# Kernel optimization log

Measured on AMD Instinct MI355X. Metric: run time of the kernel, lower is better.

Reference implementation:

```python
import math
import jax
import jax.numpy as jnp
from jax import lax

D_MODEL = 1024
BATCH = 32
SEQ = 2048
DEPTH = 1
DEC_BATCH = 8
DEC_SEQ = 16
PAST_LEN = 4096

CHUNK = 64
Q_BLOCK = 128
DIFF_HEADS = 8
DIFF_HEAD_DIM = 64
DIFF_V_DIM = 2 * DIFF_HEAD_DIM
MLA_HEADS = 16
MLA_NOPE_DIM = 64
MLA_ROPE_DIM = 32
MLA_V_DIM = 64
MLA_Q_LORA = 256
MLA_KV_LORA = 256
D_FF = 4 * D_MODEL
NUM_BUCKETS = 32
MAX_DISTANCE = 128
ROPE_THETA = 10000.0
EPS = 1e-6
NEG_INF = -1e30

DIFF_QK_W = DIFF_HEADS * 2 * DIFF_HEAD_DIM
DIFF_V_W = DIFF_HEADS * DIFF_V_DIM
IN_COLS = 2 * DIFF_QK_W + DIFF_V_W + MLA_Q_LORA + MLA_KV_LORA + MLA_ROPE_DIM + 2 * D_MODEL


def _in_splits():
    sizes = (DIFF_QK_W, DIFF_QK_W, DIFF_V_W, MLA_Q_LORA, MLA_KV_LORA, MLA_ROPE_DIM, D_MODEL, D_MODEL)
    out, acc = [], 0
    for s in sizes[:-1]:
        acc += s
        out.append(acc)
    return tuple(out)


def _rmsnorm(x, g):
    xf = x.astype(jnp.float32)
    y = xf * lax.rsqrt(jnp.mean(xf * xf, axis=-1, keepdims=True) + EPS) * g.astype(jnp.float32)
    return y.astype(x.dtype)


def _rope(x, pos):
    r = x.shape[-1]
    half = r // 2
    inv = jnp.power(ROPE_THETA, -jnp.arange(half, dtype=jnp.float32) * 2.0 / r)
    ang = pos.astype(jnp.float32)[:, None] * inv[None, :]
    ang = ang.reshape((ang.shape[0],) + (1,) * (x.ndim - 3) + (half,))
    cos, sin = jnp.cos(ang), jnp.sin(ang)
    xf = x.astype(jnp.float32)
    x1, x2 = xf[..., :half], xf[..., half:]
    return jnp.concatenate([x1 * cos - x2 * sin, x2 * cos + x1 * sin], axis=-1).astype(x.dtype)


def _t5_bias(q_pos, k_pos, table):
    rel = k_pos[None, :] - q_pos[:, None]
    half = NUM_BUCKETS // 2
    max_exact = half // 2
    n = jnp.abs(rel)
    nf = jnp.maximum(n, max_exact).astype(jnp.float32)
    large = max_exact + (jnp.log(nf / max_exact) / math.log(MAX_DISTANCE / max_exact)
                         * (half - max_exact)).astype(jnp.int32)
    large = jnp.minimum(large, half - 1)
    bucket = jnp.where(rel > 0, half, 0) + jnp.where(n < max_exact, n, large)
    return jnp.transpose(table[bucket].astype(jnp.float32), (2, 0, 1))


def _chunk_mask(q_pos, k_pos):
    return (k_pos // CHUNK)[None, :] <= (q_pos // CHUNK)[:, None]


def _sweep_queries(fn, qs, q_pos):
    t = q_pos.shape[0]
    if t <= Q_BLOCK:
        return fn(*qs, q_pos)
    nb = t // Q_BLOCK

    def to_blocks(a):
        return jnp.moveaxis(a.reshape((a.shape[0], nb, Q_BLOCK) + a.shape[2:]), 1, 0)

    out = lax.map(lambda args: fn(*args[0], args[1]),
                  (tuple(to_blocks(a) for a in qs), q_pos.reshape(nb, Q_BLOCK)))
    out = jnp.moveaxis(out, 0, 1)
    return out.reshape((out.shape[0], t) + out.shape[3:])


def _diff_attention(q, k_all, v_all, q_pos, k_pos, rel_bias, lam, subln, lambda_init):
    b, kl = k_all.shape[0], k_all.shape[1]
    k = k_all.reshape(b, kl, DIFF_HEADS, 2, DIFF_HEAD_DIM)
    scale = DIFF_HEAD_DIM ** -0.5

    def block(qb, qp):
        s = jnp.einsum('bqhnd,bkhnd->bnhqk', qb, k).astype(jnp.float32) * scale
        s = s + _t5_bias(qp, k_pos, rel_bias)[None, None]
        s = jnp.where(_chunk_mask(qp, k_pos)[None, None, None], s, NEG_INF)
        p = jax.nn.softmax(s, axis=-1)
        a = (p[:, 0] - lam * p[:, 1]).astype(v_all.dtype)
        return jnp.einsum('bhqk,bkhe->bqhe', a, v_all)

    o = _sweep_queries(block, (q,), q_pos)
    return _rmsnorm(o, subln) * (1.0 - lambda_init)


def _mla_attention(q_lat, q_rope, ckv_all, kr_all, q_pos, k_pos):
    scale = (MLA_NOPE_DIM + MLA_ROPE_DIM) ** -0.5

    def block(ql, qr, qp):
        s = (jnp.einsum('bqhc,bkc->bhqk', ql, ckv_all)
             + jnp.einsum('bqhr,bkr->bhqk', qr, kr_all)).astype(jnp.float32) * scale
        s = jnp.where(_chunk_mask(qp, k_pos)[None, None], s, NEG_INF)
        p = jax.nn.softmax(s, axis=-1).astype(ckv_all.dtype)
        return jnp.einsum('bhqk,bkc->bqhc', p, ckv_all)

    return _sweep_queries(block, (q_lat, q_rope), q_pos)


def _layer(x, q_pos, k_pos, past, layer_idx, rel_bias, norm_mix, w_in, lam_q1, lam_k1, lam_q2, lam_k2,
           diff_subln, mla_q_norm, mla_w_uq, mla_kv_norm, mla_w_uk, mla_w_uv, w_o_diff, w_o_mla, w_out,
           norm_mlp, w_up, w_down):
    b, t, _ = x.shape
    h = _rmsnorm(x, norm_mix)
    z = jnp.einsum('btd,dc->btc', h, w_in)
    q_d, k_d, v_d, c_q, c_kv, k_r, g_d, g_m = jnp.split(z, _in_splits(), axis=-1)

    k_new = k_d.reshape(b, t, DIFF_HEADS, 2 * DIFF_HEAD_DIM)
    v_new = v_d.reshape(b, t, DIFF_HEADS, DIFF_V_DIM)
    ckv_new = _rmsnorm(c_kv, mla_kv_norm)
    kr_new = _rope(k_r, q_pos)
    if past is None:
        k_all, v_all, ckv_all, kr_all = k_new, v_new, ckv_new, kr_new
    else:
        k_all = jnp.concatenate([past[0], k_new], axis=1)
        v_all = jnp.concatenate([past[1], v_new], axis=1)
        ckv_all = jnp.concatenate([past[2], ckv_new], axis=1)
        kr_all = jnp.concatenate([past[3], kr_new], axis=1)

    lambda_init = 0.8 - 0.6 * math.exp(-0.3 * layer_idx)
    lam = (jnp.exp(jnp.sum(lam_q1.astype(jnp.float32) * lam_k1.astype(jnp.float32)))
           - jnp.exp(jnp.sum(lam_q2.astype(jnp.float32) * lam_k2.astype(jnp.float32))) + lambda_init)
    q = q_d.reshape(b, t, DIFF_HEADS, 2, DIFF_HEAD_DIM)
    diff_out = _diff_attention(q, k_all, v_all, q_pos, k_pos, rel_bias, lam, diff_subln, lambda_init)

    cq = _rmsnorm(c_q, mla_q_norm)
    qm = jnp.einsum('btc,chd->bthd', cq, mla_w_uq)
    q_nope, q_rope = qm[..., :MLA_NOPE_DIM], _rope(qm[..., MLA_NOPE_DIM:], q_pos)
    q_lat = jnp.einsum('bthd,chd->bthc', q_nope, mla_w_uk)
    o_lat = _mla_attention(q_lat, q_rope, ckv_all, kr_all, q_pos, k_pos)
    mla_out = jnp.einsum('bthc,chd->bthd', o_lat, mla_w_uv)

    o_d = jnp.einsum('bthe,hed->btd', diff_out, w_o_diff)
    o_m = jnp.einsum('bthe,hed->btd', mla_out, w_o_mla)
    merged = jax.nn.sigmoid(g_d) * o_d + jax.nn.sigmoid(g_m) * o_m
    x = x + jnp.einsum('btd,de->bte', merged, w_out)

    u = jax.nn.relu(jnp.einsum('btd,df->btf', _rmsnorm(x, norm_mlp), w_up))
    x = x + jnp.einsum('btf,fd->btd', u * u, w_down)
    return x, (k_new, v_new, ckv_new, kr_new)


def setup_inputs(seed: int = 0) -> dict:
    key = jax.random.key(seed)
    ks = jax.random.split(key, 32)

    def nrm(k, shape, scale):
        return jax.random.normal(k, shape, dtype=jnp.float32) * scale

    def gain(k, shape):
        return 1.0 + nrm(k, shape, 0.05)

    L = DEPTH
    return {
        'x_prompt': nrm(ks[0], (BATCH, SEQ, D_MODEL), 1.0),
        'x_sample': nrm(ks[1], (DEC_BATCH, DEC_SEQ, D_MODEL), 1.0),
        'cache_diff_k': nrm(ks[2], (L, DEC_BATCH, PAST_LEN, DIFF_HEADS, 2 * DIFF_HEAD_DIM), 1.0),
        'cache_diff_v': nrm(ks[3], (L, DEC_BATCH, PAST_LEN, DIFF_HEADS, DIFF_V_DIM), 1.0),
        'cache_mla_ckv': nrm(ks[4], (L, DEC_BATCH, PAST_LEN, MLA_KV_LORA), 1.0),
        'cache_mla_krope': nrm(ks[5], (L, DEC_BATCH, PAST_LEN, MLA_ROPE_DIM), 1.0),
        'rel_bias': nrm(ks[6], (NUM_BUCKETS, DIFF_HEADS), 0.5),
        'norm_mix': gain(ks[7], (L, D_MODEL)),
        'w_in': nrm(ks[8], (L, D_MODEL, IN_COLS), D_MODEL ** -0.5),
        'lam_q1': nrm(ks[9], (L, DIFF_HEAD_DIM), 0.1),
        'lam_k1': nrm(ks[10], (L, DIFF_HEAD_DIM), 0.1),
        'lam_q2': nrm(ks[11], (L, DIFF_HEAD_DIM), 0.1),
        'lam_k2': nrm(ks[12], (L, DIFF_HEAD_DIM), 0.1),
        'diff_subln': gain(ks[13], (L, DIFF_V_DIM)),
        'mla_q_norm': gain(ks[14], (L, MLA_Q_LORA)),
        'mla_w_uq': nrm(ks[15], (L, MLA_Q_LORA, MLA_HEADS, MLA_NOPE_DIM + MLA_ROPE_DIM), MLA_Q_LORA ** -0.5),
        'mla_kv_norm': gain(ks[16], (L, MLA_KV_LORA)),
        'mla_w_uk': nrm(ks[17], (L, MLA_KV_LORA, MLA_HEADS, MLA_NOPE_DIM), MLA_KV_LORA ** -0.5),
        'mla_w_uv': nrm(ks[18], (L, MLA_KV_LORA, MLA_HEADS, MLA_V_DIM), MLA_KV_LORA ** -0.5),
        'w_o_diff': nrm(ks[19], (L, DIFF_HEADS, DIFF_V_DIM, D_MODEL), DIFF_V_W ** -0.5),
        'w_o_mla': nrm(ks[20], (L, MLA_HEADS, MLA_V_DIM, D_MODEL), (MLA_HEADS * MLA_V_DIM) ** -0.5),
        'w_out': nrm(ks[21], (L, D_MODEL, D_MODEL), D_MODEL ** -0.5),
        'norm_mlp': gain(ks[22], (L, D_MODEL)),
        'w_up': nrm(ks[23], (L, D_MODEL, D_FF), D_MODEL ** -0.5),
        'w_down': nrm(ks[24], (L, D_FF, D_MODEL), D_FF ** -0.5),
        'norm_final': gain(ks[25], (D_MODEL,)),
    }


def reference(x_prompt, x_sample, cache_diff_k, cache_diff_v, cache_mla_ckv, cache_mla_krope, rel_bias,
              norm_mix, w_in, lam_q1, lam_k1, lam_q2, lam_k2, diff_subln, mla_q_norm, mla_w_uq, mla_kv_norm,
              mla_w_uk, mla_w_uv, w_o_diff, w_o_mla, w_out, norm_mlp, w_up, w_down, norm_final):
    past_len = cache_diff_k.shape[2]
    pos_p = jnp.arange(x_prompt.shape[1], dtype=jnp.int32)
    pos_s = past_len + jnp.arange(x_sample.shape[1], dtype=jnp.int32)
    kpos_s = jnp.arange(past_len + x_sample.shape[1], dtype=jnp.int32)

    xp, xs = x_prompt, x_sample
    rows_p, rows_s = [], []
    for l in range(DEPTH):
        lw = (norm_mix[l], w_in[l], lam_q1[l], lam_k1[l], lam_q2[l], lam_k2[l], diff_subln[l], mla_q_norm[l],
              mla_w_uq[l], mla_kv_norm[l], mla_w_uk[l], mla_w_uv[l], w_o_diff[l], w_o_mla[l], w_out[l],
              norm_mlp[l], w_up[l], w_down[l])
        xp, rp = _layer(xp, pos_p, pos_p, None, l, rel_bias, *lw)
        past = (cache_diff_k[l], cache_diff_v[l], cache_mla_ckv[l], cache_mla_krope[l])
        xs, rs = _layer(xs, pos_s, kpos_s, past, l, rel_bias, *lw)
        rows_p.append(rp)
        rows_s.append(rs)

    y_prompt = _rmsnorm(xp, norm_final)
    y_sample = _rmsnorm(xs, norm_final)
    new_diff_k_prompt = jnp.stack([r[0] for r in rows_p])
    new_diff_v_prompt = jnp.stack([r[1] for r in rows_p])
    new_mla_ckv_prompt = jnp.stack([r[2] for r in rows_p])
    new_mla_krope_prompt = jnp.stack([r[3] for r in rows_p])
    new_diff_k_sample = jnp.stack([r[0] for r in rows_s])
    new_diff_v_sample = jnp.stack([r[1] for r in rows_s])
    new_mla_ckv_sample = jnp.stack([r[2] for r in rows_s])
    new_mla_krope_sample = jnp.stack([r[3] for r in rows_s])
    return (y_prompt, y_sample, new_diff_k_prompt, new_diff_v_prompt, new_mla_ckv_prompt, new_mla_krope_prompt,
            new_diff_k_sample, new_diff_v_sample, new_mla_ckv_sample, new_mla_krope_sample)
```

## Files before the change

### kernel.hip

```cpp
#include <hip/hip_runtime.h>
#include <hip/hip_cooperative_groups.h>
#include <cstdio>
#include <cstdint>
namespace cg = cooperative_groups;
namespace pg8 {
#define PG8_LAS __attribute__((address_space(3)))
typedef unsigned short bf16_t;
typedef short bf16x8 __attribute__((ext_vector_type(8)));
typedef float f32x4 __attribute__((ext_vector_type(4)));
typedef unsigned u32x4 __attribute__((ext_vector_type(4)));
constexpr int BM = 256, BK = 64, HALF = 128, HTB = HALF * BK * 2  , STAGE_BYTES = 8 * HTB, NXCD = 8, WGM = 8;

__host__ __device__ __forceinline__ int lds_byte(int r, int c) { const int st = (r >> 4) * 2 + (c >> 5), rr = r & 15, cc = c & 31, ob = rr * 64 + cc * 2; return st * 1024 + (ob ^ (((ob >> 9) & 1) << 5)); }
__host__ __device__ __forceinline__ void stage_rc(int b, int& R, int& C) { const int st = b / 1024, sb = b % 1024, swz = sb ^ (((sb >> 9) & 1) << 5); R = (st >> 1) * 16 + swz / 64; C = (st & 1) * 32 + (swz % 64) / 2; }
__host__ __device__ __forceinline__ int perm32(int rho) { const int n = rho >> 4, i = rho & 15; return 8 * (i >> 2) + 4 * n + (i & 3); }

struct Unit { int pm, pn; };
struct Gemm { const bf16_t* A; const bf16_t* Bt; int M, N, K; };

struct StaticOrder {
    int nM, nN, nwg, G, c;
    __host__ __device__ void init(int M, int N, int G_, int c_) { nM = M / BM; nN = N / BM; nwg = nM * nN; G = G_; c = c_; }
    __host__ __device__ bool next(int i, Unit& u) const {
        const long L = (long)i * G + c; if (L >= nwg) return false;
// ... 54 lines not shown
        PG8_STAGE(PG8_SB(1, 0), cB + kstep, voffB); PG8_STAGE(PG8_SA(1, 0), cA + kstep, voffA); PG8_STAGE(PG8_SB(1, 1), cB + hstep + kstep, voffB);
        PG8_WAIT_V(6); PG8_BAR;
    } else {
        PG8_STAGE(PG8_SB(0, 0), cB, voffB); PG8_STAGE(PG8_SA(0, 0), cA, voffA); PG8_STAGE(PG8_SB(0, 1), cB + hstep, voffB); PG8_STAGE(PG8_SA(0, 1), cA + hstep, voffA);
        if (wr == 1) PG8_BAR;
        PG8_WAIT_V(4); PG8_BAR;
        PG8_STAGE(PG8_SB(1, 0), cB + kstep, voffB); PG8_STAGE(PG8_SA(1, 0), cA + kstep, voffA); PG8_STAGE(PG8_SB(1, 1), cB + hstep + kstep, voffB);
        PG8_WAIT_V(6); PG8_BAR;
    }
    for (;;) {
        const bool has_next = S.next(ui + 1, nxt);
        const char* nA = has_next ? (const char*)g.A + (size_t)nxt.pm * tstep : cA; const char* nB = has_next ? (const char*)g.Bt + (size_t)nxt.pn * tstep : cB;
        for (int t = 0; t < nt; t += 2) {
            const bool last = (t == nt - 2);
            const char* a1 = cA + (size_t)(t + 1) * kstep;
            const char* a2 = last ? nA : cA + (size_t)(t + 2) * kstep; const char* b2 = last ? nB : cB + (size_t)(t + 2) * kstep;
            const char* a3 = a2 + kstep; const char* b3 = b2 + kstep;
            if (last && has_next) S.a_ready(nxt);
            if constexpr (SP2) {
            PG8_LDB(B0, 0, 0); PG8_LDB(B1, 0, 1); PG8_SCHED; PG8_LDA(At, 0, 0); PG8_STAGE(PG8_SA(1, 1), a1 + hstep, voffA);
            PG8_WAIT_V(8); PG8_WAIT_L(0); PG8_BAR; PG8_MMA(0, 0, At, B0); PG8_MMA(0, 1, At, B1); PG8_BAR; PG8_SCHED;
            PG8_LDA(At, 0, 1); PG8_STAGE(PG8_SB(0, 0), b2, voffB); PG8_STAGE(PG8_SB(0, 1), b2 + hstep, voffB); PG8_STAGE(PG8_SA(0, 0), a2, voffA);
            PG8_WAIT_V(8); PG8_WAIT_L(0); PG8_BAR; PG8_MMA(1, 0, At, B0); PG8_MMA(1, 1, At, B1); PG8_BAR; PG8_SCHED;
            PG8_LDB(B0, 1, 0); PG8_LDB(B1, 1, 1); PG8_SCHED; PG8_LDA(At, 1, 0); PG8_STAGE(PG8_SA(0, 1), a2 + hstep, voffA);
            PG8_WAIT_V(8); PG8_WAIT_L(0); PG8_BAR; PG8_MMA(0, 0, At, B0); PG8_MMA(0, 1, At, B1); PG8_BAR; PG8_SCHED;
            PG8_LDA(At, 1, 1); PG8_STAGE(PG8_SB(1, 0), b3, voffB); PG8_STAGE(PG8_SB(1, 1), b3 + hstep, voffB); PG8_STAGE(PG8_SA(1, 0), a3, voffA);
            PG8_WAIT_V(8); PG8_WAIT_L(0); PG8_BAR; PG8_MMA(1, 0, At, B0); PG8_MMA(1, 1, At, B1); PG8_BAR; PG8_SCHED;
            } else {
            PG8_LDB(B0, 0, 0); PG8_SCHED; PG8_LDA(At, 0, 0); PG8_STAGE(PG8_SA(1, 1), a1 + hstep, voffA);
            PG8_WAIT_L(8); PG8_BAR; PG8_WAIT_L(0); PG8_MMA(0, 0, At, B0); PG8_BAR; PG8_SCHED;
            PG8_LDB(B1, 0, 1); PG8_STAGE(PG8_SB(0, 0), b2, voffB);
            PG8_BAR; PG8_WAIT_L(0); PG8_MMA(0, 1, At, B1); PG8_BAR;
            PG8_LDA(At, 0, 1); PG8_STAGE(PG8_SA(0, 0), a2, voffA);
            PG8_BAR; PG8_WAIT_L(0); PG8_MMA(1, 0, At, B0); PG8_BAR; PG8_SCHED;
            PG8_STAGE(PG8_SB(0, 1), b2 + hstep, voffB);
            PG8_WAIT_V(6); PG8_BAR; PG8_MMA(1, 1, At, B1); PG8_BAR;
            PG8_LDB(B0, 1, 0); PG8_SCHED; PG8_LDA(At, 1, 0); PG8_STAGE(PG8_SA(0, 1), a2 + hstep, voffA);
            PG8_WAIT_L(8); PG8_BAR; PG8_WAIT_L(0); PG8_MMA(0, 0, At, B0); PG8_BAR; PG8_SCHED;
            PG8_LDB(B1, 1, 1); PG8_STAGE(PG8_SB(1, 0), b3, voffB);
            PG8_BAR; PG8_WAIT_L(0); PG8_MMA(0, 1, At, B1); PG8_BAR;
            PG8_LDA(At, 1, 1); PG8_STAGE(PG8_SA(1, 0), a3, voffA);
            PG8_BAR; PG8_WAIT_L(0); PG8_MMA(1, 0, At, B0); PG8_BAR; PG8_SCHED;
            PG8_STAGE(PG8_SB(1, 1), b3 + hstep, voffB);
            PG8_WAIT_V(6); PG8_BAR; PG8_MMA(1, 1, At, B1); PG8_BAR;
            }
        }
        if constexpr (ALIGN_EPI) { if (wr == 0) PG8_BAR; }
        if constexpr (!Epi::AFTER_DRAIN) { E(acc, cur, wr, wc, fr, fq); S.done(cur); }
        if (!has_next) break;
#pragma unroll
        for (int a = 0; a < 2; ++a)
#pragma unroll
            for (int b = 0; b < 2; ++b)
#pragma unroll
                for (int m = 0; m < 4; ++m)
#pragma unroll
                    for (int n = 0; n < 2; ++n) acc[a][b][m][n] = (f32x4){0.f, 0.f, 0.f, 0.f};
        cur = nxt; cA = nA; cB = nB; ++ui;
        if constexpr (ALIGN_EPI) { if (wr == 1) PG8_BAR; }
    }
    PG8_WAIT_V(0);
    if constexpr (!ALIGN_EPI) { if (wr == 0) PG8_BAR; }
    PG8_BAR;
    if constexpr (Epi::AFTER_DRAIN) { E.fused(acc, cur, wr, wc, fr, fq, lds, wid, lane); S.done(cur); }
#undef PG8_SA
#undef PG8_SB
#undef PG8_STAGE
#undef PG8_LDA
#undef PG8_LDB
#undef PG8_MMA
#undef PG8_WAIT_V
#undef PG8_WAIT_L
#undef PG8_BAR
#undef PG8_SCHED
}
}

#define LAS __attribute__((address_space(3)))
typedef unsigned short bf16;
typedef float f32x4 __attribute__((ext_vector_type(4)));
typedef float f32x2 __attribute__((ext_vector_type(2)));
typedef float f32x16 __attribute__((ext_vector_type(16)));
typedef short bf16x8 __attribute__((ext_vector_type(8)));
typedef short s16x4 __attribute__((ext_vector_type(4)));
typedef unsigned u32x4 __attribute__((ext_vector_type(4)));
typedef unsigned u32x2 __attribute__((ext_vector_type(2)));

constexpr int DM = 1024, NB = 32, TS = 2048, SB = 8, ST = 16, PAST = 4096;
constexpr int NPG = 2;
constexpr int RG = NB * TS / NPG;
constexpr int GBATCH = NB / NPG;
constexpr int NGRP = NPG + 1;
constexpr int NIN = 5888;
constexpr float LOG2E = 1.4426950408889634f;
constexpr float EPSN = 1e-6f;
constexpr int NSPLIT = 4;
constexpr int CACHE_ROWS = SB * PAST;

constexpr size_t O_YP = 0, O_YS = 67108864, O_KDP = 67239936, O_VDP = 134348800, O_CKVP = 201457664, O_KRP = 218234880,
                 O_KDS = 220332032, O_VDS = 220463104, O_CKVS = 220594176, O_KRS = 220626944;
constexpr size_t MiB = 1u << 20;
constexpr size_t WS_TAB = 0;
constexpr size_t WS_ROPE = 8192;
constexpr size_t WS_WIN = 1 * MiB;
constexpr size_t WS_WUQ = WS_WIN + (size_t)NIN * 1024 * 2;
constexpr size_t WS_WUKV = WS_WUQ + 1536 * 256 * 2;
constexpr size_t WS_WOD = WS_WUKV + 2048 * 256 * 2;
constexpr size_t WS_WOM = WS_WOD + 2 * MiB;
constexpr size_t WS_WOUT = WS_WOM + 2 * MiB;
constexpr size_t WS_WUP = WS_WOUT + 2 * MiB;
constexpr size_t WS_WDN = WS_WUP + 8 * MiB;
constexpr size_t WS_WEND = WS_WDN + 8 * MiB;
constexpr size_t WS_SAMP = 37 * MiB;
constexpr size_t WS_PART = 44 * MiB;
constexpr size_t WS_PO_D = WS_PART, WS_PO_M = WS_PART + 8 * MiB, WS_PM = WS_PART + 12 * MiB, WS_PL = WS_PM + 131072;
constexpr size_t WS_PROMPT = 58 * MiB;
constexpr size_t GRP_BYTES_PER_ROW = 27712;
constexpr size_t WS_NEED = WS_PROMPT + (size_t)RG * GRP_BYTES_PER_ROW;
static_assert(WS_WEND <= WS_SAMP && WS_SAMP + 256 * GRP_BYTES_PER_ROW <= WS_PART && WS_PL + 131072 <= WS_PROMPT, "ws map");
constexpr size_t C_KDC = 0, C_VDC = 64 * MiB, C_KNC = 128 * MiB, C_VMC = 192 * MiB, C_CKVC = 256 * MiB, C_KRC = 272 * MiB;

struct Args { const float* in[26]; float* out; unsigned char* ws; int pad0, pad1; };

struct Grp {
    const float* x; float* y; float* okd; float* ovd; float* ockv; float* okr;
    int nvalid, ntiles, sample;
    bf16 *QD, *KD, *VD, *QN, *U, *XN, *QR, *KN, *VM, *GD, *GM, *DO, *MO, *CQ, *CKV, *KR; float* ZS;
};
__device__ __forceinline__ Grp make_grp(const Args& a, int g) {
    Grp G; unsigned char* base; size_t RC;
    if (g == 0) {
        G.x = a.in[1]; G.y = a.out + O_YS; G.okd = a.out + O_KDS; G.ovd = a.out + O_VDS; G.ockv = a.out + O_CKVS; G.okr = a.out + O_KRS;
        G.nvalid = SB * ST; G.ntiles = 1; G.sample = 1; base = a.ws + WS_SAMP; RC = 256;
    } else {
        const size_t r0 = (size_t)(g - 1) * RG;
        G.x = a.in[0] + r0 * 1024; G.y = a.out + O_YP + r0 * 1024; G.okd = a.out + O_KDP + r0 * 1024; G.ovd = a.out + O_VDP + r0 * 1024;
        G.ockv = a.out + O_CKVP + r0 * 256; G.okr = a.out + O_KRP + r0 * 32;
        G.nvalid = RG; G.ntiles = RG / 256; G.sample = 0; base = a.ws + WS_PROMPT; RC = RG;
    }
    G.QD = (bf16*)(base); G.KD = (bf16*)(base + RC * 2048); G.VD = (bf16*)(base + RC * 4096); G.QN = (bf16*)(base + RC * 6144); G.U = (bf16*)base;
    G.XN = (bf16*)(base + RC * 8192); G.QR = (bf16*)(base + RC * 10240); G.KN = (bf16*)(base + RC * 11264); G.VM = (bf16*)(base + RC * 13312);
    G.GD = (bf16*)(base + RC * 15360); G.GM = (bf16*)(base + RC * 17408); G.DO = (bf16*)(base + RC * 19456); G.MO = (bf16*)(base + RC * 21504);
    G.ZS = (float*)(base + RC * 23552); G.CQ = (bf16*)(base + RC * 26624); G.CKV = (bf16*)(base + RC * 27136); G.KR = (bf16*)(base + RC * 27648);
    return G;
}

template <int M> __device__ __forceinline__ float swz_xor(float v) { return __int_as_float(__builtin_amdgcn_ds_swizzle(__float_as_int(v), 0x1F | (M << 10))); }
__device__ __forceinline__ float half_sum32(float v) { v += swz_xor<1>(v); v += swz_xor<2>(v); v += swz_xor<4>(v); v += swz_xor<8>(v); v += swz_xor<16>(v); return v; }
__device__ __forceinline__ float wave_sum(float v) {
    v = half_sum32(v);
    auto rr = __builtin_amdgcn_permlane32_swap(__float_as_uint(v), __float_as_uint(v), false, false);
    return __uint_as_float(rr[0]) + __uint_as_float(rr[1]);
}
__device__ __forceinline__ unsigned f2bf(float f) { unsigned u = __builtin_bit_cast(unsigned, f); return (u + 0x7fffu + ((u >> 16) & 1u)) >> 16; }
__device__ __forceinline__ unsigned pk2(float lo, float hi) { return f2bf(lo) | (f2bf(hi) << 16); }
__device__ __forceinline__ float bflo(unsigned w) { return __builtin_bit_cast(float, w << 16); }
__device__ __forceinline__ float bfhi(unsigned w) { return __builtin_bit_cast(float, w & 0xffff0000u); }
__device__ __forceinline__ void st_bf4(bf16* p, f32x4 v) { u32x2 w; w.x = pk2(v[0], v[1]); w.y = pk2(v[2], v[3]); *(u32x2*)p = w; }
__device__ __forceinline__ f32x4 ld_bf4(const bf16* p) { const u32x2 w = *(const u32x2*)p; return (f32x4){bflo(w.x), bfhi(w.x), bflo(w.y), bfhi(w.y)}; }
__device__ __forceinline__ float sigm(float x) { return 1.f / (1.f + __expf(-x)); }

#define EPI_LOOP(BODY) \
    _Pragma("unroll") for (int ai = 0; ai < 2; ++ai) _Pragma("unroll") for (int m = 0; m < 4; ++m) { const int row = u.pm * 256 + ai * 128 + wr * 64 + m * 16 + fr; const size_t rw = (size_t)row; (void)rw; \
    _Pragma("unroll") for (int bj = 0; bj < 2; ++bj) _Pragma("unroll") for (int n = 0; n < 2; ++n) { const int cl = bj * 128 + wc * 32 + n * 16 + 4 * fq; const f32x4 v = acc[ai][bj][m][n]; BODY } }

typedef const f32x4 (&AccRef)[2][2][4][2];

struct EpiIn {
    static constexpr bool PERM = false, AFTER_DRAIN = false;
    bf16 *QD, *KD, *VD, *GD, *GM; float *ZS, *okd, *ovd; int nvalid; float qs;
    __device__ __forceinline__ void operator()(AccRef acc, const pg8::Unit& u, int wr, int wc, int fr, int fq) const {
        const int t = u.pn;
        if (t < 4) { const int c0 = t * 256; EPI_LOOP( st_bf4(QD + rw * 1024 + c0 + cl, v * qs); ) }
        else if (t < 8) { const int c0 = (t - 4) * 256; EPI_LOOP( st_bf4(KD + rw * 1024 + c0 + cl, v); if (row < nvalid) *(f32x4*)(okd + rw * 1024 + c0 + cl) = v; ) }
        else if (t < 12) { const int c0 = (t - 8) * 256; EPI_LOOP( st_bf4(VD + rw * 1024 + c0 + cl, v); if (row < nvalid) *(f32x4*)(ovd + rw * 1024 + c0 + cl) = v; ) }
        else if (t < 15) { const int c0 = (t - 12) * 256; EPI_LOOP( *(f32x4*)(ZS + rw * 768 + c0 + cl) = v; ) }
        else if (t < 19) { const int c0 = (t - 15) * 256; EPI_LOOP( st_bf4(GD + rw * 1024 + c0 + cl, ((f32x4){sigm(v[0]), sigm(v[1]), sigm(v[2]), sigm(v[3])})); ) }
        else { const int c0 = (t - 19) * 256; EPI_LOOP( st_bf4(GM + rw * 1024 + c0 + cl, ((f32x4){sigm(v[0]), sigm(v[1]), sigm(v[2]), sigm(v[3])})); ) }
    }
};
struct EpiQ {
    static constexpr bool PERM = false, AFTER_DRAIN = false;
    bf16 *QN, *QR; const float* rope; int sample; float qs;
    __device__ __forceinline__ void operator()(AccRef acc, const pg8::Unit& u, int wr, int wc, int fr, int fq) const {
        const int t = u.pn;
        if (t < 4) { const int c0 = t * 256; EPI_LOOP( st_bf4(QN + rw * 1024 + c0 + cl, v * qs); ) }
        else {
            const int c0 = (t - 4) * 256;
#pragma unroll
            for (int ai = 0; ai < 2; ++ai)
#pragma unroll
                for (int m = 0; m < 4; ++m) {
                    const int row = u.pm * 256 + ai * 128 + wr * 64 + m * 16 + fr;
                    const int pos = sample ? (PAST + (row & (ST - 1))) : (row & (TS - 1));
                    const f32x4 cs0 = *(const f32x4*)(rope + (size_t)pos * 32 + 8 * fq), cs1 = *(const f32x4*)(rope + (size_t)pos * 32 + 8 * fq + 4);
#pragma unroll
                    for (int bj = 0; bj < 2; ++bj) {
                        const f32x4 x1 = acc[ai][bj][m][0], x2 = acc[ai][bj][m][1];
                        f32x4 o1, o2;
                        o1[0] = x1[0] * cs0[0] - x2[0] * cs0[1]; o2[0] = x2[0] * cs0[0] + x1[0] * cs0[1];
                        o1[1] = x1[1] * cs0[2] - x2[1] * cs0[3]; o2[1] = x2[1] * cs0[2] + x1[1] * cs0[3];
                        o1[2] = x1[2] * cs1[0] - x2[2] * cs1[1]; o2[2] = x2[2] * cs1[0] + x1[2] * cs1[1];
                        o1[3] = x1[3] * cs1[2] - x2[3] * cs1[3]; o2[3] = x2[3] * cs1[2] + x1[3] * cs1[3];
                        bf16* p = QR + (size_t)row * 512 + c0 + bj * 128 + wc * 32 + 4 * fq;
                        st_bf4(p, o1 * qs); st_bf4(p + 16, o2 * qs);
                    }
                }
        }
    }
};
struct EpiKV {
    static constexpr bool PERM = false, AFTER_DRAIN = false;
    bf16 *KN, *VM;
    __device__ __forceinline__ void operator()(AccRef acc, const pg8::Unit& u, int wr, int wc, int fr, int fq) const {
        const int t = u.pn; bf16* O = t < 4 ? KN : VM; const int c0 = (t & 3) * 256;
        EPI_LOOP( st_bf4(O + rw * 1024 + c0 + cl, v); )
    }
};
struct EpiM1 {
    static constexpr bool PERM = false, AFTER_DRAIN = false;
    const bf16* Gt; bf16* MG;
    __device__ __forceinline__ void operator()(AccRef acc, const pg8::Unit& u, int wr, int wc, int fr, int fq) const {
        const int c0 = u.pn * 256;
        EPI_LOOP( const f32x4 g = ld_bf4(Gt + rw * 1024 + c0 + cl); st_bf4(MG + rw * 1024 + c0 + cl, g * v); )
    }
};
struct EpiM2 {
    static constexpr bool PERM = false, AFTER_DRAIN = false;
    const bf16* Gt; bf16* MG;
    __device__ __forceinline__ void operator()(AccRef acc, const pg8::Unit& u, int wr, int wc, int fr, int fq) const {
        const int c0 = u.pn * 256;
        EPI_LOOP( const f32x4 g = ld_bf4(Gt + rw * 1024 + c0 + cl); const f32x4 o = ld_bf4(MG + rw * 1024 + c0 + cl); st_bf4(MG + rw * 1024 + c0 + cl, o + g * v); )
    }
};
struct EpiOut {
    static constexpr bool PERM = false, AFTER_DRAIN = false;
    const float* x; float* y; int nvalid;
    __device__ __forceinline__ void operator()(AccRef acc, const pg8::Unit& u, int wr, int wc, int fr, int fq) const {
        const int c0 = u.pn * 256;
        EPI_LOOP( if (row < nvalid) { const f32x4 b = *(const f32x4*)(x + rw * 1024 + c0 + cl); *(f32x4*)(y + rw * 1024 + c0 + cl) = b + v; } )
    }
};
struct EpiUp {
    static constexpr bool PERM = false, AFTER_DRAIN = false;
    bf16* U;
    __device__ __forceinline__ void operator()(AccRef acc, const pg8::Unit& u, int wr, int wc, int fr, int fq) const {
        const int c0 = u.pn * 256;
        EPI_LOOP( f32x4 r; r[0] = fmaxf(v[0], 0.f); r[1] = fmaxf(v[1], 0.f); r[2] = fmaxf(v[2], 0.f); r[3] = fmaxf(v[3], 0.f); st_bf4(U + rw * 4096 + c0 + cl, r * r); )
    }
};
struct EpiDown {
    static constexpr bool PERM = false, AFTER_DRAIN = false;
    float* y; int nvalid;
    __device__ __forceinline__ void operator()(AccRef acc, const pg8::Unit& u, int wr, int wc, int fr, int fq) const {
        const int c0 = u.pn * 256;
        EPI_LOOP( if (row < nvalid) { float* p = y + rw * 1024 + c0 + cl; *(f32x4*)p = *(const f32x4*)p + v; } )
    }
};

template <class Epi>
__device__ __forceinline__ void run_gemm(LAS unsigned char* lds, const bf16* A, const bf16* Bt, int M, int N, int K, const Epi& E, const int tid_in) {
    pg8::Gemm g{A, Bt, M, N, K}; pg8::StaticOrder S; S.init(M, N, (int)gridDim.x, (int)blockIdx.x);
    pg8::gemm_phase<Epi, pg8::StaticOrder, true, true>(lds, g, S, E, tid_in);
}

__device__ __forceinline__ void rms_rows_bf16(const float* src, bf16* dst, const float* gain, int nvalid, int ntotal, int gw, int ngw, int lane) {
    for (int r = gw; r < ntotal; r += ngw) {
        u32x2* o8 = (u32x2*)(dst + (size_t)r * 1024) + lane;
        if (r >= nvalid) {
#pragma unroll
            for (int j = 0; j < 4; ++j) o8[64 * j] = (u32x2){0u, 0u};
            continue;
        }
        const f32x4* xr = (const f32x4*)(src + (size_t)r * 1024) + lane;
        f32x4 v[4]; float s = 0.f;
#pragma unroll
        for (int j = 0; j < 4; ++j) { v[j] = xr[64 * j]; s += (v[j][0] * v[j][0] + v[j][1] * v[j][1]) + (v[j][2] * v[j][2] + v[j][3] * v[j][3]); }
        const float rs = 1.0f / sqrtf(wave_sum(s) * (1.f / 1024.f) + EPSN);
#pragma unroll
        for (int j = 0; j < 4; ++j) { const f32x4 g = ((const f32x4*)gain)[lane + 64 * j]; const f32x4 o = v[j] * rs * g; o8[64 * j] = (u32x2){pk2(o[0], o[1]), pk2(o[2], o[3])}; }
    }
}
__device__ __forceinline__ void rms_rows_f32_inplace(float* y, const float* gain, int nvalid, int gw, int ngw, int lane) {
    for (int r = gw; r < nvalid; r += ngw) {
        f32x4* xr = (f32x4*)(y + (size_t)r * 1024) + lane;
        f32x4 v[4]; float s = 0.f;
#pragma unroll
        for (int j = 0; j < 4; ++j) { v[j] = xr[64 * j]; s += (v[j][0] * v[j][0] + v[j][1] * v[j][1]) + (v[j][2] * v[j][2] + v[j][3] * v[j][3]); }
        const float rs = 1.0f / sqrtf(wave_sum(s) * (1.f / 1024.f) + EPSN);
#pragma unroll
        for (int j = 0; j < 4; ++j) { const f32x4 g = ((const f32x4*)gain)[lane + 64 * j]; xr[64 * j] = v[j] * rs * g; }
    }
}
__device__ __forceinline__ void phase_small(const Grp& G, const float* gq, const float* gkv, const float* rope, int gw, int ngw, int lane) {
    const int ntotal = G.ntiles * 256;
    for (int r = gw; r < ntotal; r += ngw) {
        const float* z = G.ZS + (size_t)r * 768;
        const f32x4 cq = ((const f32x4*)z)[lane], ck = ((const f32x4*)(z + 256))[lane];
        const float s1 = wave_sum((cq[0] * cq[0] + cq[1] * cq[1]) + (cq[2] * cq[2] + cq[3] * cq[3]));
        const float s2 = wave_sum((ck[0] * ck[0] + ck[1] * ck[1]) + (ck[2] * ck[2] + ck[3] * ck[3]));
        const float r1 = 1.0f / sqrtf(s1 * (1.f / 256.f) + EPSN), r2 = 1.0f / sqrtf(s2 * (1.f / 256.f) + EPSN);
        const f32x4 o1 = cq * r1 * ((const f32x4*)gq)[lane], o2 = ck * r2 * ((const f32x4*)gkv)[lane];
        ((u32x2*)(G.CQ + (size_t)r * 256))[lane] = (u32x2){pk2(o1[0], o1[1]), pk2(o1[2], o1[3])};
        ((u32x2*)(G.CKV + (size_t)r * 256))[lane] = (u32x2){pk2(o2[0], o2[1]), pk2(o2[2], o2[3])};
        if (r < G.nvalid) ((f32x4*)(G.ockv + (size_t)r * 256))[lane] = o2;
        if (lane < 16) {
            const int pos = G.sample ? (PAST + (r & (ST - 1))) : (r & (TS - 1));
            const float x1 = z[512 + lane], x2 = z[512 + 16 + lane];
            const f32x2 cs = *(const f32x2*)(rope + (size_t)pos * 32 + 2 * lane);
            const float a = x1 * cs[0] - x2 * cs[1], b = x2 * cs[0] + x1 * cs[1];
            G.KR[(size_t)r * 32 + lane] = (bf16)f2bf(a); G.KR[(size_t)r * 32 + 16 + lane] = (bf16)f2bf(b);
            if (r < G.nvalid) { G.okr[(size_t)r * 32 + lane] = a; G.okr[(size_t)r * 32 + 16 + lane] = b; }
        }
    }
}

__device__ __forceinline__ void tr_item(const float* W, int K, int N, bf16* WT, int k0, int n0, int drow0, LAS float* scr, int lane) {
#pragma unroll 8
    for (int i = 0; i < 32; ++i) { const int kk = 2 * i + (lane >> 5); scr[kk * 33 + (lane & 31)] = W[(size_t)(k0 + kk) * N + n0 + (lane & 31)]; }
    asm volatile("s_waitcnt lgkmcnt(0)" ::: "memory");
    const int c = lane & 7;
#pragma unroll
    for (int j = 0; j < 4; ++j) { const int n = (lane >> 3) + 8 * j; const LAS float* s = scr + (8 * c) * 33 + n;
        u32x4 o; o.x = pk2(s[0 * 33], s[1 * 33]); o.y = pk2(s[2 * 33], s[3 * 33]); o.z = pk2(s[4 * 33], s[5 * 33]); o.w = pk2(s[6 * 33], s[7 * 33]);
        *(u32x4*)(WT + (size_t)(drow0 + n) * K + k0 + 8 * c) = o; }
    asm volatile("s_waitcnt lgkmcnt(0)" ::: "memory");
}
__device__ __forceinline__ int map_in(int n0) {
    if (n0 < 3616) return n0;
    if (n0 < 4640) return n0 - 3616 + 3840;
    return n0 - 4640 + 4864;
}
__device__ __forceinline__ int map_uq(int n0) { const int hh = n0 / 96, d0 = n0 % 96; return d0 < 64 ? hh * 64 + d0 : 1024 + hh * 32 + (d0 - 64); }
__device__ __forceinline__ void cvt8(const float* src, bf16* dst, size_t n8, size_t gt, size_t ngt) {
    for (size_t i = gt; i < n8; i += ngt) { const f32x4 a = ((const f32x4*)src)[2 * i], b = ((const f32x4*)src)[2 * i + 1];
        ((u32x4*)dst)[i] = (u32x4){pk2(a[0], a[1]), pk2(a[2], a[3]), pk2(b[0], b[1]), pk2(b[2], b[3])}; }
}
__device__ __forceinline__ void phase_prologue(const Args& a, LAS unsigned char* lds, int gw, int ngw, int lane, int wave) {
    unsigned char* ws = a.ws;
    LAS float* scr = (LAS float*)(lds + wave * 16384);
    constexpr int I_IN = 16 * 177, I_UQ = 4 * 48, I_UK = 4 * 32, I_UV = 4 * 32, I_O = 16 * 32, I_UP = 16 * 128, I_DN = 64 * 32;
    constexpr int NITEMS = I_IN + I_UQ + I_UK + I_UV + 3 * I_O + I_UP + I_DN;
    for (int it = gw; it < NITEMS; it += ngw) {
        int r = it;
        if (r < I_IN) { const int kb = r / 177, nb = r % 177; tr_item(a.in[8], 1024, 5664, (bf16*)(ws + WS_WIN), 64 * kb, 32 * nb, map_in(32 * nb), scr, lane); continue; } r -= I_IN;
        if (r < I_UQ) { const int kb = r / 48, nb = r % 48; tr_item(a.in[15], 256, 1536, (bf16*)(ws + WS_WUQ), 64 * kb, 32 * nb, map_uq(32 * nb), scr, lane); continue; } r -= I_UQ;
        if (r < I_UK) { const int kb = r / 32, nb = r % 32; tr_item(a.in[17], 256, 1024, (bf16*)(ws + WS_WUKV), 64 * kb, 32 * nb, 32 * nb, scr, lane); continue; } r -= I_UK;
        if (r < I_UV) { const int kb = r / 32, nb = r % 32; tr_item(a.in[18], 256, 1024, (bf16*)(ws + WS_WUKV), 64 * kb, 32 * nb, 1024 + 32 * nb, scr, lane); continue; } r -= I_UV;
        if (r < I_O) { const int kb = r / 32, nb = r % 32; tr_item(a.in[19], 1024, 1024, (bf16*)(ws + WS_WOD), 64 * kb, 32 * nb, 32 * nb, scr, lane); continue; } r -= I_O;
        if (r < I_O) { const int kb = r / 32, nb = r % 32; tr_item(a.in[20], 1024, 1024, (bf16*)(ws + WS_WOM), 64 * kb, 32 * nb, 32 * nb, scr, lane); continue; } r -= I_O;
        if (r < I_O) { const int kb = r / 32, nb = r % 32; tr_item(a.in[21], 1024, 1024, (bf16*)(ws + WS_WOUT), 64 * kb, 32 * nb, 32 * nb, scr, lane); continue; } r -= I_O;
        if (r < I_UP) { const int kb = r / 128, nb = r % 128; tr_item(a.in[23], 1024, 4096, (bf16*)(ws + WS_WUP), 64 * kb, 32 * nb, 32 * nb, scr, lane); continue; } r -= I_UP;
        { const int kb = r / 32, nb = r % 32; tr_item(a.in[24], 4096, 1024, (bf16*)(ws + WS_WDN), 64 * kb, 32 * nb, 32 * nb, scr, lane); }
    }
    const size_t gt = (size_t)gw * 64 + lane, ngt = (size_t)ngw * 64;
    { u32x4* z = (u32x4*)(ws + WS_WIN + (size_t)3616 * 2048); for (size_t i = gt; i < (size_t)224 * 128; i += ngt) z[i] = (u32x4){0u, 0u, 0u, 0u}; }
    unsigned char* cb = ws + WS_PROMPT;
    cvt8(a.in[2], (bf16*)(cb + C_KDC), (size_t)CACHE_ROWS * 128, gt, ngt);
    cvt8(a.in[3], (bf16*)(cb + C_VDC), (size_t)CACHE_ROWS * 128, gt, ngt);
    cvt8(a.in[4], (bf16*)(cb + C_CKVC), (size_t)CACHE_ROWS * 32, gt, ngt);
    cvt8(a.in[5], (bf16*)(cb + C_KRC), (size_t)CACHE_ROWS * 4, gt, ngt);
    float* tab = (float*)(ws + WS_TAB);
    for (size_t i = gt; i < 8 * 192; i += ngt) {
        const int h = (int)i / 192, idx = (int)i % 192, rel = idx - 128, n = rel < 0 ? -rel : rel;
        int bucket = n;
        if (n >= 8) { int j = (31 - __clz(n * n)) - 6; bucket = 8 + j; if (bucket > 15) bucket = 15; }
        if (rel > 0) bucket += 16;
        tab[i] = (a.in[6][bucket * 8 + h] - a.in[6][15 * 8 + h]) * LOG2E;
    }
    if (gt == 0) {
        float d1 = 0.f, d2 = 0.f;
        for (int i = 0; i < 64; ++i) { d1 += a.in[9][i] * a.in[10][i]; d2 += a.in[11][i] * a.in[12][i]; }
        tab[1536] = expf(d1) - expf(d2) + 0.2f;
    }
    float* rope = (float*)(ws + WS_ROPE);
    for (size_t i = gt; i < (size_t)(PAST + ST) * 16; i += ngt) {
        const int pos = (int)(i >> 4), k = (int)(i & 15);
        const float inv = __builtin_amdgcn_exp2f(-(float)k * 0.8304820237218406f);
        const float ang = (float)pos * inv;
        const double rev = (double)ang * 0.15915494309189535;
        const float fr = (float)(rev - __builtin_rint(rev));
        rope[2 * i] = __builtin_amdgcn_cosf(fr); rope[2 * i + 1] = __builtin_amdgcn_sinf(fr);
    }
}

#ifndef ATTMASK
#define ATTMASK 15
#endif
constexpr int AL_TAB = 0, AL_WSF = 6144, AL_TILE = 8192;

__device__ __forceinline__ int crow(int r, int hi) { return (r & 3) + 8 * (r >> 2) + 4 * hi; }
__device__ __forceinline__ float xmax32(float v) { auto rr = __builtin_amdgcn_permlane32_swap(__float_as_uint(v), __float_as_uint(v), false, false); return fmaxf(__uint_as_float(rr[0]), __uint_as_float(rr[1])); }
__device__ __forceinline__ float xsum32(float v) { auto rr = __builtin_amdgcn_permlane32_swap(__float_as_uint(v), __float_as_uint(v), false, false); return __uint_as_float(rr[0]) + __uint_as_float(rr[1]); }
typedef __bf16 bf16x2_t __attribute__((ext_vector_type(2)));
__device__ __forceinline__ unsigned cvtpk(float lo, float hi) { f32x2 v = {lo, hi}; bf16x2_t b = __builtin_convertvector(v, bf16x2_t); return __builtin_bit_cast(unsigned, b); }
__device__ __forceinline__ bf16x8 pack8(float a0, float a1, float a2, float a3, float a4, float a5, float a6, float a7) {
    u32x4 w = {cvtpk(a0, a1), cvtpk(a2, a3), cvtpk(a4, a5), cvtpk(a6, a7)}; return __builtin_bit_cast(bf16x8, w);
}
typedef short v4i16_t __attribute__((ext_vector_type(4)));
__device__ __forceinline__ s16x4 vtr(const LAS unsigned char* p) { return __builtin_bit_cast(s16x4, __builtin_amdgcn_ds_read_tr16_b64_v4i16((LAS v4i16_t*)p)); }

template <int DQK, int DV> struct AttnState { bf16x8 qf[DQK / 16]; f32x16 o[DV / 32]; f32x16 negm; float m, l; };
constexpr float ATT_THR = 8.0f;

template <int DQK, int DV, bool HAS_BIAS>
__device__ __forceinline__ void attn_tile(AttnState<DQK, DV>& st, const LAS unsigned char* Kt, const LAS unsigned char* Vt, int bias_mode, const LAS float* tab, int rel0, int nkeys, bool first, LAS float* wsf, int lane) {
    constexpr int PK = DQK * 2 + 16, PV = DV * 2 + 64, KS = DQK / 16, NDB = DV / 32;
    const int q = lane & 31, hi = lane >> 5;
    f32x16 p0, p1;
    const LAS unsigned char* kp = Kt + q * PK + hi * 16;
    bf16x8 ka[KS], kb[KS];
#pragma unroll
    for (int ks = 0; ks < KS; ++ks) { ka[ks] = *(const LAS bf16x8*)(kp + ks * 32); kb[ks] = *(const LAS bf16x8*)(kp + 32 * PK + ks * 32); }
    if (HAS_BIAS && bias_mode == 2) {
        asm volatile("" ::: "memory");
// ... 514 lines not shown
```

Measured before the change: 5.009 ms.

## Use permuted GEMM epilogues with 16-byte stores and hardware bf16 conversion

Turns on the PERM column permutation for most GEMM epilogues. Each lane then owns 8 contiguous output columns and writes 16-byte bf16 or paired float4 stores instead of 8-byte ones. Software round-to-nearest bf16 packing is replaced with the hardware vector conversion, compiler memory barriers are added per row group, and K is hidden from constant folding. The aim is fewer, wider global memory transactions and cheaper conversion. The cost is a dependency on the permuted B layout being correct in gemm_phase, plus possible scheduling side effects.

Measured after the change: 4.766 ms. -4.9%, faster.

```diff
diff --git a/kernel.hip b/kernel.hip
--- a/kernel.hip
+++ b/kernel.hip
@@ -230,8 +230,9 @@
     auto rr = __builtin_amdgcn_permlane32_swap(__float_as_uint(v), __float_as_uint(v), false, false);
     return __uint_as_float(rr[0]) + __uint_as_float(rr[1]);
 }
-__device__ __forceinline__ unsigned f2bf(float f) { unsigned u = __builtin_bit_cast(unsigned, f); return (u + 0x7fffu + ((u >> 16) & 1u)) >> 16; }
-__device__ __forceinline__ unsigned pk2(float lo, float hi) { return f2bf(lo) | (f2bf(hi) << 16); }
+typedef __bf16 bf16x2_hw __attribute__((ext_vector_type(2)));
+__device__ __forceinline__ unsigned pk2(float lo, float hi) { f32x2 v = {lo, hi}; bf16x2_hw b = __builtin_convertvector(v, bf16x2_hw); return __builtin_bit_cast(unsigned, b); }
+__device__ __forceinline__ unsigned f2bf(float f) { return pk2(f, 0.f) & 0xffffu; }
 __device__ __forceinline__ float bflo(unsigned w) { return __builtin_bit_cast(float, w << 16); }
 __device__ __forceinline__ float bfhi(unsigned w) { return __builtin_bit_cast(float, w & 0xffff0000u); }
 __device__ __forceinline__ void st_bf4(bf16* p, f32x4 v) { u32x2 w; w.x = pk2(v[0], v[1]); w.y = pk2(v[2], v[3]); *(u32x2*)p = w; }
@@ -240,21 +241,27 @@
 
 #define EPI_LOOP(BODY) \
     _Pragma("unroll") for (int ai = 0; ai < 2; ++ai) _Pragma("unroll") for (int m = 0; m < 4; ++m) { const int row = u.pm * 256 + ai * 128 + wr * 64 + m * 16 + fr; const size_t rw = (size_t)row; (void)rw; \
-    _Pragma("unroll") for (int bj = 0; bj < 2; ++bj) _Pragma("unroll") for (int n = 0; n < 2; ++n) { const int cl = bj * 128 + wc * 32 + n * 16 + 4 * fq; const f32x4 v = acc[ai][bj][m][n]; BODY } }
-
+    _Pragma("unroll") for (int bj = 0; bj < 2; ++bj) _Pragma("unroll") for (int n = 0; n < 2; ++n) { const int cl = bj * 128 + wc * 32 + n * 16 + 4 * fq; const f32x4 v = acc[ai][bj][m][n]; BODY } asm volatile("" ::: "memory"); }
+
+#define EPI_LOOP_P(...) \
+    _Pragma("unroll") for (int ai = 0; ai < 2; ++ai) _Pragma("unroll") for (int m = 0; m < 4; ++m) { const int row = u.pm * 256 + ai * 128 + wr * 64 + m * 16 + fr; const size_t rw = (size_t)row; (void)rw; \
+    _Pragma("unroll") for (int bj = 0; bj < 2; ++bj) { const int cl = bj * 128 + wc * 32 + 8 * fq; const f32x4 v0 = acc[ai][bj][m][0], v1 = acc[ai][bj][m][1]; __VA_ARGS__ } asm volatile("" ::: "memory"); }
+__device__ __forceinline__ void st_bf8(bf16* p, f32x4 a, f32x4 b) { u32x4 w; w.x = pk2(a[0], a[1]); w.y = pk2(a[2], a[3]); w.z = pk2(b[0], b[1]); w.w = pk2(b[2], b[3]); *(u32x4*)p = w; }
+__device__ __forceinline__ void ld_bf8(const bf16* p, f32x4& a, f32x4& b) { const u32x4 w = *(const u32x4*)p; a = (f32x4){bflo(w.x), bfhi(w.x), bflo(w.y), bfhi(w.y)}; b = (f32x4){bflo(w.z), bfhi(w.z), bflo(w.w), bfhi(w.w)}; }
+__device__ __forceinline__ f32x4 sigm4(f32x4 v) { return (f32x4){sigm(v[0]), sigm(v[1]), sigm(v[2]), sigm(v[3])}; }
 typedef const f32x4 (&AccRef)[2][2][4][2];
 
 struct EpiIn {
-    static constexpr bool PERM = false, AFTER_DRAIN = false;
+    static constexpr bool PERM = true, AFTER_DRAIN = false;
     bf16 *QD, *KD, *VD, *GD, *GM; float *ZS, *okd, *ovd; int nvalid; float qs;
     __device__ __forceinline__ void operator()(AccRef acc, const pg8::Unit& u, int wr, int wc, int fr, int fq) const {
         const int t = u.pn;
-        if (t < 4) { const int c0 = t * 256; EPI_LOOP( st_bf4(QD + rw * 1024 + c0 + cl, v * qs); ) }
-        else if (t < 8) { const int c0 = (t - 4) * 256; EPI_LOOP( st_bf4(KD + rw * 1024 + c0 + cl, v); if (row < nvalid) *(f32x4*)(okd + rw * 1024 + c0 + cl) = v; ) }
-        else if (t < 12) { const int c0 = (t - 8) * 256; EPI_LOOP( st_bf4(VD + rw * 1024 + c0 + cl, v); if (row < nvalid) *(f32x4*)(ovd + rw * 1024 + c0 + cl) = v; ) }
-        else if (t < 15) { const int c0 = (t - 12) * 256; EPI_LOOP( *(f32x4*)(ZS + rw * 768 + c0 + cl) = v; ) }
-        else if (t < 19) { const int c0 = (t - 15) * 256; EPI_LOOP( st_bf4(GD + rw * 1024 + c0 + cl, ((f32x4){sigm(v[0]), sigm(v[1]), sigm(v[2]), sigm(v[3])})); ) }
-        else { const int c0 = (t - 19) * 256; EPI_LOOP( st_bf4(GM + rw * 1024 + c0 + cl, ((f32x4){sigm(v[0]), sigm(v[1]), sigm(v[2]), sigm(v[3])})); ) }
+        if (t < 4) { const int c0 = t * 256; EPI_LOOP_P( st_bf8(QD + rw * 1024 + c0 + cl, v0 * qs, v1 * qs); ) }
+        else if (t < 8) { const int c0 = (t - 4) * 256; EPI_LOOP_P( st_bf8(KD + rw * 1024 + c0 + cl, v0, v1); if (row < nvalid) { float* o = okd + rw * 1024 + c0 + cl; *(f32x4*)o = v0; *(f32x4*)(o + 4) = v1; } ) }
+        else if (t < 12) { const int c0 = (t - 8) * 256; EPI_LOOP_P( st_bf8(VD + rw * 1024 + c0 + cl, v0, v1); if (row < nvalid) { float* o = ovd + rw * 1024 + c0 + cl; *(f32x4*)o = v0; *(f32x4*)(o + 4) = v1; } ) }
+        else if (t < 15) { const int c0 = (t - 12) * 256; EPI_LOOP_P( float* o = ZS + rw * 768 + c0 + cl; *(f32x4*)o = v0; *(f32x4*)(o + 4) = v1; ) }
+        else if (t < 19) { const int c0 = (t - 15) * 256; EPI_LOOP_P( st_bf8(GD + rw * 1024 + c0 + cl, sigm4(v0), sigm4(v1)); ) }
+        else { const int c0 = (t - 19) * 256; EPI_LOOP_P( st_bf8(GM + rw * 1024 + c0 + cl, sigm4(v0), sigm4(v1)); ) }
     }
 };
 struct EpiQ {
@@ -283,62 +290,65 @@
                         bf16* p = QR + (size_t)row * 512 + c0 + bj * 128 + wc * 32 + 4 * fq;
                         st_bf4(p, o1 * qs); st_bf4(p + 16, o2 * qs);
                     }
+                    asm volatile("" ::: "memory");
                 }
         }
     }
 };
 struct EpiKV {
-    static constexpr bool PERM = false, AFTER_DRAIN = false;
+    static constexpr bool PERM = true, AFTER_DRAIN = false;
     bf16 *KN, *VM;
     __device__ __forceinline__ void operator()(AccRef acc, const pg8::Unit& u, int wr, int wc, int fr, int fq) const {
         const int t = u.pn; bf16* O = t < 4 ? KN : VM; const int c0 = (t & 3) * 256;
-        EPI_LOOP( st_bf4(O + rw * 1024 + c0 + cl, v); )
+        EPI_LOOP_P( st_bf8(O + rw * 1024 + c0 + cl, v0, v1); )
     }
 };
 struct EpiM1 {
-    static constexpr bool PERM = false, AFTER_DRAIN = false;
+    static constexpr bool PERM = true, AFTER_DRAIN = false;
     const bf16* Gt; bf16* MG;
     __device__ __forceinline__ void operator()(AccRef acc, const pg8::Unit& u, int wr, int wc, int fr, int fq) const {
         const int c0 = u.pn * 256;
-        EPI_LOOP( const f32x4 g = ld_bf4(Gt + rw * 1024 + c0 + cl); st_bf4(MG + rw * 1024 + c0 + cl, g * v); )
+        EPI_LOOP_P( f32x4 g0, g1; ld_bf8(Gt + rw * 1024 + c0 + cl, g0, g1); st_bf8(MG + rw * 1024 + c0 + cl, g0 * v0, g1 * v1); )
     }
 };
 struct EpiM2 {
-    static constexpr bool PERM = false, AFTER_DRAIN = false;
+    static constexpr bool PERM = true, AFTER_DRAIN = false;
     const bf16* Gt; bf16* MG;
     __device__ __forceinline__ void operator()(AccRef acc, const pg8::Unit& u, int wr, int wc, int fr, int fq) const {
         const int c0 = u.pn * 256;
-        EPI_LOOP( const f32x4 g = ld_bf4(Gt + rw * 1024 + c0 + cl); const f32x4 o = ld_bf4(MG + rw * 1024 + c0 + cl); st_bf4(MG + rw * 1024 + c0 + cl, o + g * v); )
+        EPI_LOOP_P( f32x4 g0, g1, o0, o1; ld_bf8(Gt + rw * 1024 + c0 + cl, g0, g1); ld_bf8(MG + rw * 1024 + c0 + cl, o0, o1); st_bf8(MG + rw * 1024 + c0 + cl, o0 + g0 * v0, o1 + g1 * v1); )
     }
 };
 struct EpiOut {
-    static constexpr bool PERM = false, AFTER_DRAIN = false;
+    static constexpr bool PERM = true, AFTER_DRAIN = false;
     const float* x; float* y; int nvalid;
     __device__ __forceinline__ void operator()(AccRef acc, const pg8::Unit& u, int wr, int wc, int fr, int fq) const {
         const int c0 = u.pn * 256;
-        EPI_LOOP( if (row < nvalid) { const f32x4 b = *(const f32x4*)(x + rw * 1024 + c0 + cl); *(f32x4*)(y + rw * 1024 + c0 + cl) = b + v; } )
+        EPI_LOOP_P( if (row < nvalid) { const float* xb = x + rw * 1024 + c0 + cl; float* o = y + rw * 1024 + c0 + cl; const f32x4 b0 = *(const f32x4*)xb, b1 = *(const f32x4*)(xb + 4); *(f32x4*)o = b0 + v0; *(f32x4*)(o + 4) = b1 + v1; } )
     }
 };
 struct EpiUp {
-    static constexpr bool PERM = false, AFTER_DRAIN = false;
+    static constexpr bool PERM = true, AFTER_DRAIN = false;
     bf16* U;
     __device__ __forceinline__ void operator()(AccRef acc, const pg8::Unit& u, int wr, int wc, int fr, int fq) const {
         const int c0 = u.pn * 256;
-        EPI_LOOP( f32x4 r; r[0] = fmaxf(v[0], 0.f); r[1] = fmaxf(v[1], 0.f); r[2] = fmaxf(v[2], 0.f); r[3] = fmaxf(v[3], 0.f); st_bf4(U + rw * 4096 + c0 + cl, r * r); )
+        EPI_LOOP_P( f32x4 r0, r1; r0[0] = fmaxf(v0[0], 0.f); r0[1] = fmaxf(v0[1], 0.f); r0[2] = fmaxf(v0[2], 0.f); r0[3] = fmaxf(v0[3], 0.f); r1[0] = fmaxf(v1[0], 0.f); r1[1] = fmaxf(v1[1], 0.f); r1[2] = fmaxf(v1[2], 0.f); r1[3] = fmaxf(v1[3], 0.f);
+                    st_bf8(U + rw * 4096 + c0 + cl, r0 * r0, r1 * r1); )
     }
 };
 struct EpiDown {
-    static constexpr bool PERM = false, AFTER_DRAIN = false;
+    static constexpr bool PERM = true, AFTER_DRAIN = false;
     float* y; int nvalid;
     __device__ __forceinline__ void operator()(AccRef acc, const pg8::Unit& u, int wr, int wc, int fr, int fq) const {
         const int c0 = u.pn * 256;
-        EPI_LOOP( if (row < nvalid) { float* p = y + rw * 1024 + c0 + cl; *(f32x4*)p = *(const f32x4*)p + v; } )
+        EPI_LOOP_P( if (row < nvalid) { float* p = y + rw * 1024 + c0 + cl; const f32x4 b0 = *(const f32x4*)p, b1 = *(const f32x4*)(p + 4); *(f32x4*)p = b0 + v0; *(f32x4*)(p + 4) = b1 + v1; } )
     }
 };
 
 template <class Epi>
 __device__ __forceinline__ void run_gemm(LAS unsigned char* lds, const bf16* A, const bf16* Bt, int M, int N, int K, const Epi& E, const int tid_in) {
-    pg8::Gemm g{A, Bt, M, N, K}; pg8::StaticOrder S; S.init(M, N, (int)gridDim.x, (int)blockIdx.x);
+    int Kr = K; asm volatile("" : "+s"(Kr));
+    pg8::Gemm g{A, Bt, M, N, Kr}; pg8::StaticOrder S; S.init(M, N, (int)gridDim.x, (int)blockIdx.x);
     pg8::gemm_phase<Epi, pg8::StaticOrder, true, true>(lds, g, S, E, tid_in);
 }
 
```
